# Kernel tuning notes

Hardware: AMD Instinct MI355X
Metric: run time of the kernel (lower is better)

Reference implementation:

```python
import jax, jax.numpy as jnp
from jax import lax

D_MODEL = 1024
BATCH = 1
SEQ = 16384
DEPTH = 4

PLE_DIM = 256
SC_WIDTH = 512
SC_CONV = 3
GLA_HEADS = 4
GLA_DK = 64
GLA_DV = 128
GLA_GATE_RANK = 16
GLA_TAU = 16.0
GLA_CHUNK = 64
MLA_HEADS = 4
MLA_NOPE = 128
MLA_ROPE = 64
MLA_V = 128
MLA_Q_RANK = 256
MLA_KV_RANK = 128
ROPE_THETA = 10000.0
Q_BLOCK = 128
N_GROUPS = 8
EXPERTS_PER_GROUP = 8
N_EXPERTS = N_GROUPS * EXPERTS_PER_GROUP
TOP_K = 2
EXPERT_HIDDEN = 256
MOE_BLOCK = 128
DN_ALPHA = (2 * DEPTH) ** 0.25
DN_BETA = (8 * DEPTH) ** -0.25
LN_EPS = 1e-5
RMS_EPS = 1e-6

GLA_QK = GLA_HEADS * GLA_DK
GLA_VW = GLA_HEADS * GLA_DV
MLA_QK = MLA_NOPE + MLA_ROPE
MLA_VW = MLA_HEADS * MLA_V
IN_SPLIT_SIZES = (SC_WIDTH, SC_WIDTH, SC_WIDTH,
                  GLA_QK, GLA_QK, GLA_VW, GLA_GATE_RANK, GLA_VW,
                  MLA_Q_RANK, MLA_KV_RANK, MLA_ROPE,
                  D_MODEL, D_MODEL, D_MODEL)
IN_WIDTH = 3 * SC_WIDTH + 2 * GLA_QK + 2 * GLA_VW + GLA_GATE_RANK + MLA_Q_RANK + MLA_KV_RANK + MLA_ROPE + 3 * D_MODEL
BR_WIDTH = SC_WIDTH + GLA_VW + MLA_VW


def _split_points():
    pts, acc = [], 0
    for s in IN_SPLIT_SIZES[:-1]:
        acc += s
        pts.append(acc)
    return pts


def layer_norm(x, g, b):
    xf = x.astype(jnp.float32)
    mu = jnp.mean(xf, axis=-1, keepdims=True)
    xc = xf - mu
    var = jnp.mean(xc * xc, axis=-1, keepdims=True)
    return (xc * lax.rsqrt(var + LN_EPS) * g + b).astype(x.dtype)


def rms_norm(x, g):
    xf = x.astype(jnp.float32)
    return (xf * lax.rsqrt(jnp.mean(xf * xf, axis=-1, keepdims=True) + RMS_EPS) * g).astype(x.dtype)


def rope_tables(positions, dim):
    inv = 1.0 / (ROPE_THETA ** (jnp.arange(0, dim, 2, dtype=jnp.float32) / dim))
    ang = positions.astype(jnp.float32)[..., None] * inv
    return jnp.cos(ang), jnp.sin(ang)


def apply_rope(x, cos, sin):
    xf = x.astype(jnp.float32)
    x1, x2 = jnp.split(xf, 2, axis=-1)
    c, s = cos[:, :, None, :], sin[:, :, None, :]
    return jnp.concatenate([x1 * c - x2 * s, x1 * s + x2 * c], axis=-1).astype(x.dtype)


def short_gated_conv(b_gate, c_gate, xv, w_conv):
    u = c_gate * xv
    y = lax.conv_general_dilated(u, w_conv[:, None, :].astype(u.dtype), window_strides=(1,),
                                 padding=[(SC_CONV - 1, 0)],
                                 dimension_numbers=('NWC', 'WIO', 'NWC'),
                                 feature_group_count=u.shape[-1])
    return b_gate * y


def gla_chunked(q, k, v, log_a, r, norm_g):
    B, S, _ = q.shape
    C, N, H = GLA_CHUNK, S // GLA_CHUNK, GLA_HEADS
    f32 = jnp.float32
    qf = q.astype(f32).reshape(B, N, C, H, GLA_DK) * (GLA_DK ** -0.5)
    kf = k.astype(f32).reshape(B, N, C, H, GLA_DK)
    vf = v.astype(f32).reshape(B, N, C, H, GLA_DV)
    g = log_a.astype(f32).reshape(B, N, C, H, GLA_DK)
    b = jnp.cumsum(g, axis=2)
    b_last = b[:, :, -1]
    q_e = qf * jnp.exp(b)
    k_e = kf * jnp.exp(-b)
    k_t = kf * jnp.exp(b_last[:, :, None] - b)
    causal = jnp.tril(jnp.ones((C, C), dtype=bool))
    a = jnp.einsum('bnihd,bnjhd->bnhij', q_e, k_e)
    a = jnp.where(causal, a, 0.0)
    o_intra = jnp.einsum('bnhij,bnjhe->bnihe', a, vf)
    kv = jnp.einsum('bnjhd,bnjhe->bnhde', k_t, vf)
    decay = jnp.exp(b_last)

    def step(state, inp):
        kv_n, d_n = inp
        return d_n[..., None] * state + kv_n, state

    _, s_prev = lax.scan(step, jnp.zeros((B, H, GLA_DK, GLA_DV), f32),
                         (jnp.moveaxis(kv, 1, 0), jnp.moveaxis(decay, 1, 0)))
    s_prev = jnp.moveaxis(s_prev, 0, 1)
    o_inter = jnp.einsum('bnihd,bnhde->bnihe', q_e, s_prev)
    o = (o_intra + o_inter).reshape(B, S, H, GLA_DV)
    o = rms_norm(o, norm_g) * jax.nn.silu(r.astype(f32).reshape(B, S, H, GLA_DV))
    return o.reshape(B, S, GLA_VW).astype(v.dtype)


def causal_block_attention(q, k, v):
    B, S, H, Dh = q.shape
    nqb = S // Q_BLOCK
    scale = Dh ** -0.5
    qb = jnp.moveaxis(q.reshape(B, nqb, Q_BLOCK, H, Dh), 1, 0)
    k_pos = jnp.arange(S)

    def one_block(args):
        q_blk, blk = args
        s = jnp.einsum('bqhd,bkhd->bhqk', q_blk, k, preferred_element_type=jnp.float32) * scale
        q_pos = blk * Q_BLOCK + jnp.arange(Q_BLOCK)
        s = jnp.where(k_pos[None, :] <= q_pos[:, None], s, -jnp.inf)
        pr = jax.nn.softmax(s, axis=-1)
        return jnp.einsum('bhqk,bkhd->bqhd', pr.astype(v.dtype), v)

    out = lax.map(one_block, (qb, jnp.arange(nqb)))
    return jnp.moveaxis(out, 0, 1).reshape(B, S, H, v.shape[-1])


def mla(c_q, c_kv, k_rope_raw, q_norm_g, kv_norm_g, w_uq, w_ukv, cos, sin):
    B, S, _ = c_q.shape
    H = MLA_HEADS
    q = (rms_norm(c_q, q_norm_g) @ w_uq).reshape(B, S, H, MLA_QK)
    q_nope, q_rope = q[..., :MLA_NOPE], q[..., MLA_NOPE:]
    kv = (rms_norm(c_kv, kv_norm_g) @ w_ukv).reshape(B, S, H, MLA_NOPE + MLA_V)
    k_nope, v = kv[..., :MLA_NOPE], kv[..., MLA_NOPE:]
    q_rope = apply_rope(q_rope, cos, sin)
    k_rope = apply_rope(k_rope_raw[:, :, None, :], cos, sin)
    q = jnp.concatenate([q_nope, q_rope], axis=-1)
    k = jnp.concatenate([k_nope, jnp.broadcast_to(k_rope, (B, S, H, MLA_ROPE))], axis=-1)
    return causal_block_attention(q, k, v).reshape(B, S, MLA_VW)


def hier_moe(x, w_grp, b_grp, w_exp, b_exp, w_gate, w_up, w_down):
    B, S, D = x.shape
    T = B * S
    xt = x.reshape(T, D)
    grp_logits = (xt @ w_grp).astype(jnp.float32) + b_grp
    grp_prob = jax.nn.softmax(grp_logits, axis=-1)
    g_top = jnp.argmax(grp_logits, axis=-1)
    p_g = jnp.take_along_axis(grp_prob, g_top[:, None], axis=1)[:, 0]
    exp_logits = jnp.einsum('td,dge->tge', xt, w_exp).astype(jnp.float32) + b_exp
    sel = jnp.take_along_axis(exp_logits, g_top[:, None, None], axis=1)[:, 0]
    top_vals, top_idx = lax.top_k(sel, TOP_K)
    weights = p_g[:, None] * jax.nn.softmax(top_vals, axis=-1)
    expert_id = g_top[:, None] * EXPERTS_PER_GROUP + top_idx

    A = T * TOP_K
    flat_e = expert_id.reshape(A).astype(jnp.int32)
    order = jnp.argsort(flat_e)
    sorted_e = flat_e[order]
    counts = jnp.zeros((N_EXPERTS,), jnp.int32).at[flat_e].add(1)
    padded = (counts + MOE_BLOCK - 1) // MOE_BLOCK * MOE_BLOCK
    pad_end = jnp.cumsum(padded)
    pad_start = pad_end - padded
    start = jnp.cumsum(counts) - counts
    dest = pad_start[sorted_e] + jnp.arange(A, dtype=jnp.int32) - start[sorted_e]
    nb = -(-A // MOE_BLOCK) + N_EXPERTS
    row_token = jnp.full((nb * MOE_BLOCK,), T, jnp.int32).at[dest].set((order // TOP_K).astype(jnp.int32))
    block_expert = jnp.minimum(jnp.searchsorted(pad_end, jnp.arange(nb) * MOE_BLOCK, side='right'),
                               N_EXPERTS - 1)
    x_pad = jnp.concatenate([xt, jnp.zeros((1, D), xt.dtype)], axis=0)

    def run_block(args):
        tok, e = args
        xb = x_pad[tok]
        h = jax.nn.silu(xb @ w_gate[e]) * (xb @ w_up[e])
        return h @ w_down[e]

    y_rows = lax.map(run_block, (row_token.reshape(nb, MOE_BLOCK), block_expert))
    y_rows = y_rows.reshape(nb * MOE_BLOCK, D)
    y_assign = jnp.zeros((A, D), y_rows.dtype).at[order].set(y_rows[dest])
    y = jnp.sum(y_assign.reshape(T, TOP_K, D).astype(jnp.float32) * weights[..., None], axis=1)
    return y.reshape(B, S, D).astype(x.dtype)


def setup_inputs(seed: int = 0) -> dict:
    key = jax.random.key(seed)
    ks = iter(jax.random.split(key, 32))
    f32 = jnp.float32

    def nrm(shape, fan_in, scale=1.0):
        return jax.random.normal(next(ks), shape, f32) * (scale * fan_in ** -0.5)

    def gain(shape):
        return 1.0 + 0.02 * jax.random.normal(next(ks), shape, f32)

    def bias(shape):
        return 0.01 * jax.random.normal(next(ks), shape, f32)

    L = DEPTH
    return {
        "x": jax.random.normal(next(ks), (BATCH, SEQ, D_MODEL), f32),
        "p": jax.random.normal(next(ks), (DEPTH, BATCH, SEQ, PLE_DIM), f32),
        "positions": jnp.broadcast_to(jnp.arange(SEQ, dtype=jnp.int32)[None, :], (BATCH, SEQ)),
        "ln0_g": gain((D_MODEL,)),
        "ln0_b": bias((D_MODEL,)),
        "w_in": nrm((L, D_MODEL, IN_WIDTH), D_MODEL),
        "w_conv": nrm((L, SC_CONV, SC_WIDTH), SC_CONV),
        "w_gla_gate": nrm((L, GLA_GATE_RANK, GLA_QK), GLA_GATE_RANK),
        "b_gla_gate": bias((L, GLA_QK)),
        "gla_norm_g": gain((L, GLA_DV)),
        "mla_q_norm_g": gain((L, MLA_Q_RANK)),
        "mla_kv_norm_g": gain((L, MLA_KV_RANK)),
        "w_uq": nrm((L, MLA_Q_RANK, MLA_HEADS * MLA_QK), MLA_Q_RANK),
        "w_ukv": nrm((L, MLA_KV_RANK, MLA_HEADS * (MLA_NOPE + MLA_V)), MLA_KV_RANK),
        "w_br": nrm((L, BR_WIDTH, D_MODEL), SC_WIDTH, DN_BETA),
        "w_o": nrm((L, D_MODEL, D_MODEL), D_MODEL, DN_BETA),
        "ln1_g": gain((L, D_MODEL)),
        "ln1_b": bias((L, D_MODEL)),
        "w_grp": nrm((L, D_MODEL, N_GROUPS), D_MODEL),
        "b_grp": bias((L, N_GROUPS)),
        "w_exp": nrm((L, D_MODEL, N_GROUPS, EXPERTS_PER_GROUP), D_MODEL),
        "b_exp": bias((L, N_GROUPS, EXPERTS_PER_GROUP)),
        "w_gate": nrm((L, N_EXPERTS, D_MODEL, EXPERT_HIDDEN), D_MODEL),
        "w_up": nrm((L, N_EXPERTS, D_MODEL, EXPERT_HIDDEN), D_MODEL, DN_BETA),
        "w_down": nrm((L, N_EXPERTS, EXPERT_HIDDEN, D_MODEL), EXPERT_HIDDEN, DN_BETA),
        "ln2_g": gain((L, D_MODEL)),
        "ln2_b": bias((L, D_MODEL)),
        "w_ple_gate": nrm((L, D_MODEL, D_MODEL), D_MODEL),
        "b_ple_gate": bias((L, D_MODEL)),
        "w_ple_up": nrm((L, PLE_DIM, D_MODEL), PLE_DIM, DN_BETA),
        "ln3_g": gain((L, D_MODEL)),
        "ln3_b": bias((L, D_MODEL)),
    }


def reference(x, p, positions, ln0_g, ln0_b, w_in, w_conv, w_gla_gate, b_gla_gate, gla_norm_g,
              mla_q_norm_g, mla_kv_norm_g, w_uq, w_ukv, w_br, w_o, ln1_g, ln1_b,
              w_grp, b_grp, w_exp, b_exp, w_gate, w_up, w_down, ln2_g, ln2_b,
              w_ple_gate, b_ple_gate, w_ple_up, ln3_g, ln3_b):
    cos, sin = rope_tables(positions, MLA_ROPE)
    split_pts = _split_points()
    x = layer_norm(x, ln0_g, ln0_b)
    for i in range(DEPTH):
        h = x @ w_in[i]
        (a_b, a_c, a_x, gq, gk, gv, g_lr, g_r, c_q, c_kv, k_rope,
         gt_a, gt_b, gt_c) = jnp.split(h, split_pts, axis=-1)
        y_a = short_gated_conv(a_b, a_c, a_x, w_conv[i])
        log_a = jax.nn.log_sigmoid((g_lr @ w_gla_gate[i]).astype(jnp.float32) + b_gla_gate[i]) / GLA_TAU
        y_b = gla_chunked(gq, gk, gv, log_a, g_r, gla_norm_g[i])
# ... rest of the reference not shown
```

## Files before the change

kernel.hip:

```cpp
#include <hip/hip_runtime.h>
#include <hip/hip_bf16.h>
#include <stdint.h>

constexpr int T = 16384, D = 1024, DEPTH = 4, PLE = 256;
constexpr int NE = 64, EH = 256;
constexpr int INW = 6608;
constexpr int O_GV = 2048;
constexpr float DN_ALPHA = 1.681792830507429f;
constexpr int LCAP = 32768;
#define LAS __attribute__((address_space(3)))
typedef unsigned short bf16_t;
typedef short bf16x8 __attribute__((ext_vector_type(8)));
typedef float f32x4 __attribute__((ext_vector_type(4)));
typedef float f32x16 __attribute__((ext_vector_type(16)));
typedef unsigned u32x4 __attribute__((ext_vector_type(4)));
typedef unsigned u32x2 __attribute__((ext_vector_type(2)));
typedef float f32x2 __attribute__((ext_vector_type(2)));
constexpr int NBLK = 256, NTHR = 512;
constexpr int STAGE_BYTES = 131072, LDS_BYTES = 147456 + 512, XBW_OFF = 147456 + 256;
constexpr int HW = 6144;
constexpr int H_AB = 0, H_AC = 512, H_AX = 1024, H_GQ = 1536, H_GK = 1792, H_GR = 2048, H_CQ = 2560, H_CKV = 2816, H_KR = 2944, H_GLR = 3008, H_GTA = 3072, H_GTB = 4096, H_GTC = 5120;

__device__ __forceinline__ unsigned cvt_pk_bf16(float lo, float hi) { unsigned r; asm volatile("v_cvt_pk_bf16_f32 %0, %1, %2" : "=v"(r) : "v"(lo), "v"(hi)); return r; }
constexpr int WTAB_OFF = 147456;
// ... 155 lines not shown
    return 3536 + (s - 3072); } };
struct MapOff { int off; __device__ __forceinline__ int operator()(int s) const { return off + s; } };struct MegaP {
    const float* w_in; bf16_t* Wb_in; bf16_t* Wb_gv; const bf16_t* Xb; bf16_t* Hp; bf16_t* GVt; float* ssq_q; float* ssq_kv;
};
struct SchedIn : ge::NoCarry {
    const char* Xb; const char* Wm; const char* Wg; int c, G, gv;
    __device__ __forceinline__ bool next(int i, ge::Unit& u) const {
        const int L = i * G + c;
        if (gv) { if (L >= 128) return false; u.g = 0; u.pm = L >> 1; u.pn = 8 + (L & 1); return true; }
        if (L >= 1536) return false;
        if (L < 1408) { u.g = 0; ge::tile_order(L, 64, 22, u.pm, u.pn); if (u.pn >= 8) u.pn += 2; } else { u.g = 1; const int l = L - 1408; u.pm = l & 1; u.pn = l >> 1; }
        return true; }
    __device__ __forceinline__ const char* aptr(const ge::Unit& u) const { return u.g == 0 ? Xb + (size_t)u.pm * 256 * D * 2 : Wg + (size_t)u.pm * 256 * D * 2; }
    __device__ __forceinline__ const char* bptr(const ge::Unit& u) const { return u.g == 0 ? Wm + (size_t)u.pn * 256 * D * 2 : Xb + (size_t)u.pn * 256 * D * 2; }
};
template <int GV> struct EpiIn {
    bf16_t* Hp; bf16_t* GVt; float* ssq_q; float* ssq_kv;
    __device__ __forceinline__ void operator()(ge::Acc& acc, const ge::Unit& u, int wr, int wc, int fr, int fq) const {
        if (GV == 0 || (GV == 2 && u.g == 0)) {
            const int row0 = u.pm * 256 + wr * 64 + fr, col0 = u.pn * 256 + wc * 32 + 8 * fq;
            const bool sg = u.pn >= 12;
#pragma unroll
            for (int ai = 0; ai < 2; ++ai)
#pragma unroll
                for (int m = 0; m < 4; ++m) { const int row = row0 + ai * 128 + m * 16; bf16_t* rp = Hp + (size_t)row * HW + col0;
                    float sq0 = 0.f, sq1 = 0.f;
#pragma unroll
                    for (int bj = 0; bj < 2; ++bj) { f32x4 v0 = acc[ai][bj][m][0], v1 = acc[ai][bj][m][1];
                        if (sg) {
#pragma unroll
                            for (int j = 0; j < 4; ++j) { v0[j] = frcp(1.f + __expf(-v0[j])); v1[j] = frcp(1.f + __expf(-v1[j])); } }
                        const float s = v0[0] * v0[0] + v0[1] * v0[1] + v0[2] * v0[2] + v0[3] * v0[3] + v1[0] * v1[0] + v1[1] * v1[1] + v1[2] * v1[2] + v1[3] * v1[3];
                        if (bj == 0) sq0 = s; else sq1 = s;
                        u32x4 o = {cvt_pk_bf16(v0[0], v0[1]), cvt_pk_bf16(v0[2], v0[3]), cvt_pk_bf16(v1[0], v1[1]), cvt_pk_bf16(v1[2], v1[3])};
                        *(u32x4*)(rp + bj * 128) = o; }
                    if (u.pn == 10 || u.pn == 11) {
                        float s = (u.pn == 10) ? (sq0 + sq1) : sq0;
                        { const int ln = fq * 16 + fr; s += shx(s, 16, ln); s += shx(s, 32, ln); }
                        if (fq == 0) { float* dst = (u.pn == 10 ? ssq_q : ssq_kv); dst[(size_t)wc * T + row] = s; } } }
        } else {
#pragma unroll
            for (int ai = 0; ai < 2; ++ai)
#pragma unroll
                for (int m = 0; m < 4; ++m) { const int r = u.pm * 256 + ai * 128 + wr * 64 + m * 16 + fr, h = r >> 7, e = r & 127;
#pragma unroll
                    for (int bj = 0; bj < 2; ++bj) { const int t0 = u.pn * 256 + bj * 128 + wc * 32 + 8 * fq;
                        const int chunk = t0 >> 6, p0 = (t0 & 48) + ((t0 & 8) >> 1);
                        bf16_t* base = GVt + ((size_t)(chunk * 4 + h) * 128 + e) * 64;
                        const f32x4 v0 = acc[ai][bj][m][0], v1 = acc[ai][bj][m][1];
                        u32x2 o0 = {cvt_pk_bf16(v0[0], v0[1]), cvt_pk_bf16(v0[2], v0[3])}, o1 = {cvt_pk_bf16(v1[0], v1[1]), cvt_pk_bf16(v1[2], v1[3])};
                        *(u32x2*)(base + p0) = o0; *(u32x2*)(base + p0 + 8) = o1; } }
        }
    }
};
constexpr float QSCALE = 0.07216878364870322f * 1.4426950408889634f;
struct MapQ { __device__ __forceinline__ int operator()(int s) const {
    if (s < 512) return (s >> 7) * 192 + (s & 127);
    const int s2 = s - 512, bj = s2 >> 7, w = s2 & 127; return (w >> 5) * 192 + 128 + bj * 32 + (w & 31); } };
struct MapKV { int voff; __device__ __forceinline__ int operator()(int s) const { return (s >> 7) * 256 + voff + (s & 127); } };

struct MlaP {
    const float* w_uq; const float* w_ukv; const float* qn_g; const float* kvn_g;
    bf16_t* Wb_uq; bf16_t* Wb_uk; bf16_t* Wb_uv;
    const bf16_t* Hp; const float* ssq_q; const float* ssq_kv; const float* cs; const float* sn;
    bf16_t* Qb; bf16_t* KnImg; bf16_t* VtImg; bf16_t* KrImg; float* Opart; float* MLpart; float* Yc;
};
__device__ __forceinline__ float rstd4(const float* ssq, int row, float invw) {
    const float s = (ssq[row] + ssq[T + row]) + (ssq[2 * T + row] + ssq[3 * T + row]); return rsqrtf(s * invw + 1e-6f); }

template <int mode> struct SchedMla : ge::NoCarry { const char* A; const char* B; int c, G;
    __device__ __forceinline__ bool next(int i, ge::Unit& u) const {
        if (c < 0) return false;
        const int L = i * G + c; u.g = mode;
        if (mode == 0) { if (L >= 192) return false; u.pm = L / 3; u.pn = L % 3; }
        else if (mode == 1) { if (L >= 128) return false; u.pm = L >> 1; u.pn = L & 1; }
        else { if (L >= 128) return false; u.pm = L & 1; u.pn = L >> 1; }
        return true; }
    __device__ __forceinline__ const char* aptr(const ge::Unit& u) const { return mode == 2 ? A + (size_t)u.pm * 256 * 256 * 2 : A + (size_t)u.pm * 256 * HW * 2; }
    __device__ __forceinline__ const char* bptr(const ge::Unit& u) const { return mode == 2 ? B + (size_t)u.pn * 256 * HW * 2 : B + (size_t)u.pn * 256 * 256 * 2; }
};
template <int MODE> struct EpiMla { MlaP p;
    __device__ __forceinline__ void operator()(ge::Acc& acc, const ge::Unit& u, int wr, int wc, int fr, int fq) const {
        if constexpr (MODE == 0) {
#pragma unroll
            for (int ai = 0; ai < 2; ++ai)
#pragma unroll
                for (int m = 0; m < 4; ++m) { asm volatile("" ::: "memory"); const int t = u.pm * 256 + ai * 128 + wr * 64 + m * 16 + fr; const float rs = rstd4(p.ssq_q, t, 1.f / 256.f) * QSCALE;
                    if (u.pn < 2) {
#pragma unroll
                        for (int bj = 0; bj < 2; ++bj) { const int c0 = u.pn * 256 + bj * 128 + wc * 32 + 8 * fq, head = c0 >> 7, dim = c0 & 127;
                            const f32x4 v0 = acc[ai][bj][m][0] * rs, v1 = acc[ai][bj][m][1] * rs;
                            u32x4 o = {cvt_pk_bf16(v0[0], v0[1]), cvt_pk_bf16(v0[2], v0[3]), cvt_pk_bf16(v1[0], v1[1]), cvt_pk_bf16(v1[2], v1[3])};
                            *(u32x4*)(p.Qb + (size_t)t * 768 + head * 192 + dim) = o; }
                    } else { const int head = wc, i0 = 8 * fq;
                        float o1[8], o2[8];
#pragma unroll
                        for (int n = 0; n < 2; ++n) { const f32x4 c4 = *(const f32x4*)(p.cs + (size_t)t * 32 + i0 + 4 * n), s4 = *(const f32x4*)(p.sn + (size_t)t * 32 + i0 + 4 * n);
#pragma unroll
                            for (int j = 0; j < 4; ++j) { const float x1 = acc[ai][0][m][n][j] * rs, x2 = acc[ai][1][m][n][j] * rs; o1[4 * n + j] = x1 * c4[j] - x2 * s4[j]; o2[4 * n + j] = x1 * s4[j] + x2 * c4[j]; } }
                        u32x4 a = {cvt_pk_bf16(o1[0], o1[1]), cvt_pk_bf16(o1[2], o1[3]), cvt_pk_bf16(o1[4], o1[5]), cvt_pk_bf16(o1[6], o1[7])};
                        u32x4 b = {cvt_pk_bf16(o2[0], o2[1]), cvt_pk_bf16(o2[2], o2[3]), cvt_pk_bf16(o2[4], o2[5]), cvt_pk_bf16(o2[6], o2[7])};
                        *(u32x4*)(p.Qb + (size_t)t * 768 + head * 192 + 128 + i0) = a; *(u32x4*)(p.Qb + (size_t)t * 768 + head * 192 + 160 + i0) = b; } }
        } else if constexpr (MODE == 1) {
#pragma unroll
            for (int ai = 0; ai < 2; ++ai)
#pragma unroll
                for (int m = 0; m < 4; ++m) { asm volatile("" ::: "memory"); const int t = u.pm * 256 + ai * 128 + wr * 64 + m * 16 + fr; const float rs = rstd4(p.ssq_kv, t, 1.f / 128.f);
                    const int tile = t >> 6, key = t & 63;
#pragma unroll
                    for (int bj = 0; bj < 2; ++bj) { const int c0 = u.pn * 256 + bj * 128 + wc * 32 + 8 * fq, head = c0 >> 7, chunk = (c0 & 127) >> 3;
                        const f32x4 v0 = acc[ai][bj][m][0] * rs, v1 = acc[ai][bj][m][1] * rs;
                        u32x4 o = {cvt_pk_bf16(v0[0], v0[1]), cvt_pk_bf16(v0[2], v0[3]), cvt_pk_bf16(v1[0], v1[1]), cvt_pk_bf16(v1[2], v1[3])};
                        *(u32x4*)((char*)p.KnImg + ((size_t)(head * 256 + tile) * 16384) + key * 256 + ((chunk ^ (key & 15)) << 4)) = o; } }
        } else {
#pragma unroll
            for (int bj = 0; bj < 2; ++bj) { const int t0 = u.pn * 256 + bj * 128 + wc * 32 + 8 * fq;
                float rs[8];
#pragma unroll
                for (int j = 0; j < 8; ++j) rs[j] = rstd4(p.ssq_kv, t0 + j, 1.f / 128.f);
                const int tile = t0 >> 6, p0 = (t0 & 48) + ((t0 & 8) >> 1);
#pragma unroll
                for (int ai = 0; ai < 2; ++ai)
#pragma unroll
                    for (int m = 0; m < 4; ++m) { asm volatile("" ::: "memory"); const int r = u.pm * 256 + ai * 128 + wr * 64 + m * 16 + fr, head = r >> 7, d = r & 127;
                        char* base = (char*)p.VtImg + ((size_t)(head * 256 + tile) * 16384) + d * 128;
                        const f32x4 v0 = acc[ai][bj][m][0], v1 = acc[ai][bj][m][1];
                        u32x2 o0 = {cvt_pk_bf16(v0[0] * rs[0], v0[1] * rs[1]), cvt_pk_bf16(v0[2] * rs[2], v0[3] * rs[3])};
                        u32x2 o1 = {cvt_pk_bf16(v1[0] * rs[4], v1[1] * rs[5]), cvt_pk_bf16(v1[2] * rs[6], v1[3] * rs[7])};
                        const int sw = (d >> 1) & 7, pa = p0, pb = p0 + 8;
                        *(u32x2*)(base + (((pa >> 3) ^ sw) << 4) + (pa & 7) * 2) = o0;
                        *(u32x2*)(base + (((pb >> 3) ^ sw) << 4) + (pb & 7) * 2) = o1; } }
        }
    }
};
__device__ __forceinline__ void kr_phase(const MlaP& p, int gtid, int gthreads) {
    for (int idx = gtid; idx < T * 4; idx += gthreads) { const int t = idx >> 2, c = idx & 3, i0 = 8 * c;
        const u32x4 a = *(const u32x4*)(p.Hp + (size_t)t * HW + H_KR + i0), b = *(const u32x4*)(p.Hp + (size_t)t * HW + H_KR + 32 + i0);
        float o1[8], o2[8];
#pragma unroll
        for (int n = 0; n < 2; ++n) { const f32x4 c4 = *(const f32x4*)(p.cs + (size_t)t * 32 + i0 + 4 * n), s4 = *(const f32x4*)(p.sn + (size_t)t * 32 + i0 + 4 * n);
#pragma unroll
            for (int j = 0; j < 4; ++j) { const int e = 4 * n + j; const unsigned wa = a[e >> 1], wb = b[e >> 1];
                const float x1 = (e & 1) ? bfhi(wa) : bflo(wa), x2 = (e & 1) ? bfhi(wb) : bflo(wb);
                o1[e] = x1 * c4[j] - x2 * s4[j]; o2[e] = x1 * s4[j] + x2 * c4[j]; } }
        u32x4 oa = {cvt_pk_bf16(o1[0], o1[1]), cvt_pk_bf16(o1[2], o1[3]), cvt_pk_bf16(o1[4], o1[5]), cvt_pk_bf16(o1[6], o1[7])};
        u32x4 ob = {cvt_pk_bf16(o2[0], o2[1]), cvt_pk_bf16(o2[2], o2[3]), cvt_pk_bf16(o2[4], o2[5]), cvt_pk_bf16(o2[6], o2[7])};
        const int tile = t >> 6, key = t & 63, sw = (key >> 1) & 7;
        char* base = (char*)p.KrImg + (size_t)tile * 8192 + key * 128;
        *(u32x4*)(base + ((c ^ sw) << 4)) = oa; *(u32x4*)(base + (((c + 4) ^ sw) << 4)) = ob; }
}
constexpr int ATT_STEPS = 130;
__device__ __forceinline__ void attn_item(LAS unsigned char* lds, const MlaP& p, int head, int b, int j0, int j1, int slot) {
    const int tid = tid_now(), wid = __builtin_amdgcn_readfirstlane(tid >> 6), lane = tid & 63, q = lane & 31, hh = lane >> 5;
    const int trow = b * 256 + wid * 32 + q;
    bf16x8 qf[12];
    { const bf16_t* qp = p.Qb + (size_t)trow * 768 + head * 192 + 8 * hh;
#pragma unroll
      for (int s = 0; s < 12; ++s) qf[s] = *(const bf16x8*)(qp + 16 * s); }
    f32x16 O[4];
#pragma unroll
    for (int d = 0; d < 4; ++d)
#pragma unroll
        for (int r = 0; r < 16; ++r) O[d][r] = 0.f;
    float m_run = -1e30f, l_run = 0.f;
    const char* knb = (const char*)p.KnImg + (size_t)head * 256 * 16384; const char* vtb = (const char*)p.VtImg + (size_t)head * 256 * 16384; const char* krb = (const char*)p.KrImg;
    const unsigned lo = (unsigned)lane * 16u;
#define AT_ISSUE(j, bi) do { const unsigned _bo = (unsigned)(bi) * 40960u; \
        __builtin_amdgcn_global_load_lds((const unsigned*)(knb + (size_t)(j) * 16384 + (wid * 2) * 1024 + lo), (LAS unsigned*)(lds + _bo + (wid * 2) * 1024), 16, 0, 0); \
        __builtin_amdgcn_global_load_lds((const unsigned*)(knb + (size_t)(j) * 16384 + (wid * 2 + 1) * 1024 + lo), (LAS unsigned*)(lds + _bo + (wid * 2 + 1) * 1024), 16, 0, 0); \
        __builtin_amdgcn_global_load_lds((const unsigned*)(krb + (size_t)(j) * 8192 + wid * 1024 + lo), (LAS unsigned*)(lds + _bo + 16384 + wid * 1024), 16, 0, 0); \
        __builtin_amdgcn_global_load_lds((const unsigned*)(vtb + (size_t)(j) * 16384 + (wid * 2) * 1024 + lo), (LAS unsigned*)(lds + _bo + 24576 + (wid * 2) * 1024), 16, 0, 0); \
        __builtin_amdgcn_global_load_lds((const unsigned*)(vtb + (size_t)(j) * 16384 + (wid * 2 + 1) * 1024 + lo), (LAS unsigned*)(lds + _bo + 24576 + (wid * 2 + 1) * 1024), 16, 0, 0); } while (0)
    const int kn_off0 = q * 256, kn_sw = q & 15, kr_off0 = q * 128, kr_sw = (q >> 1) & 7;
    const int vt_sw = (q >> 1) & 7;
    constexpr float THR = 8.f;
    AT_ISSUE(j0, 0);
    if (j0 + 1 < j1) AT_ISSUE(j0 + 1, 1);
    bool first = true;
    for (int j = j0; j < j1; ++j) {
        const int cur = (j - j0) % 3;
        if (j + 1 < j1) asm volatile("s_waitcnt vmcnt(5)" ::: "memory"); else asm volatile("s_waitcnt vmcnt(0)" ::: "memory");
        __builtin_amdgcn_s_barrier(); asm volatile("" ::: "memory");
        if (j + 2 < j1) AT_ISSUE(j + 2, (j + 2 - j0) % 3);
        const int jj = j - 4 * b;
        if (!(jj >= 0 && 64 * jj > 32 * wid + 31)) {
            LAS unsigned char* bb = lds + cur * 40960;
            const float mref = first ? 0.f : m_run;
            f32x16 S0, S1;
#pragma unroll
            for (int r = 0; r < 16; ++r) { S0[r] = -mref; S1[r] = -mref; }
#pragma unroll
            for (int s = 0; s < 8; ++s) {
                const bf16x8 k0 = *(const LAS bf16x8*)(bb + kn_off0 + (((2 * s + hh) ^ kn_sw) << 4));
                const bf16x8 k1 = *(const LAS bf16x8*)(bb + 8192 + kn_off0 + (((2 * s + hh) ^ kn_sw) << 4));
                S0 = __builtin_amdgcn_mfma_f32_32x32x16_bf16(k0, qf[s], S0, 0, 0, 0);
                S1 = __builtin_amdgcn_mfma_f32_32x32x16_bf16(k1, qf[s], S1, 0, 0, 0); }
#pragma unroll
            for (int s = 0; s < 4; ++s) {
                const bf16x8 k0 = *(const LAS bf16x8*)(bb + 16384 + kr_off0 + (((2 * s + hh) ^ kr_sw) << 4));
                const bf16x8 k1 = *(const LAS bf16x8*)(bb + 16384 + 4096 + kr_off0 + (((2 * s + hh) ^ kr_sw) << 4));
                S0 = __builtin_amdgcn_mfma_f32_32x32x16_bf16(k0, qf[8 + s], S0, 0, 0, 0);
                S1 = __builtin_amdgcn_mfma_f32_32x32x16_bf16(k1, qf[8 + s], S1, 0, 0, 0); }
            if (jj >= 0) {
                const int dq = wid * 32 + q - 64 * jj - 4 * hh;
                const float NEG = -__builtin_inff();
#pragma unroll
                for (int r = 0; r < 16; ++r) { const int c = (r & 3) + 8 * (r >> 2);
                    if (c > dq) S0[r] = NEG;
                    if (c + 32 > dq) S1[r] = NEG; } }
            float mx = S0[0];
#pragma unroll
            for (int r = 1; r < 16; ++r) mx = fmaxf(mx, S0[r]);
#pragma unroll
            for (int r = 0; r < 16; ++r) mx = fmaxf(mx, S1[r]);
            { auto rr = __builtin_amdgcn_permlane32_swap(__float_as_uint(mx), __float_as_uint(mx), false, false); mx = fmaxf(__uint_as_float(rr[0]), __uint_as_float(rr[1])); }
            float alpha = 1.f;
            if (first || !__all(mx <= THR)) {
                const float mn = fmaxf(m_run, mref + mx), sh = mn - mref;
                alpha = __builtin_amdgcn_exp2f(m_run - mn); m_run = mn;
#pragma unroll
                for (int r = 0; r < 16; ++r) { S0[r] -= sh; S1[r] -= sh; }
#pragma unroll
                for (int d = 0; d < 4; ++d)
#pragma unroll
                    for (int r = 0; r < 16; ++r) O[d][r] *= alpha;
                first = false;
            }
            float sum = 0.f;
#pragma unroll
            for (int r = 0; r < 16; ++r) { S0[r] = __builtin_amdgcn_exp2f(S0[r]); S1[r] = __builtin_amdgcn_exp2f(S1[r]); sum += S0[r] + S1[r]; }
            l_run = l_run * alpha + sum;
            bf16x8 pf[4];
#pragma unroll
            for (int h2 = 0; h2 < 2; ++h2) {
                u32x4 a = {cvt_pk_bf16(S0[8 * h2 + 0], S0[8 * h2 + 1]), cvt_pk_bf16(S0[8 * h2 + 2], S0[8 * h2 + 3]), cvt_pk_bf16(S0[8 * h2 + 4], S0[8 * h2 + 5]), cvt_pk_bf16(S0[8 * h2 + 6], S0[8 * h2 + 7])};
                u32x4 c = {cvt_pk_bf16(S1[8 * h2 + 0], S1[8 * h2 + 1]), cvt_pk_bf16(S1[8 * h2 + 2], S1[8 * h2 + 3]), cvt_pk_bf16(S1[8 * h2 + 4], S1[8 * h2 + 5]), cvt_pk_bf16(S1[8 * h2 + 6], S1[8 * h2 + 7])};
                pf[h2] = *(bf16x8*)&a; pf[2 + h2] = *(bf16x8*)&c; }
#pragma unroll
            for (int d = 0; d < 4; ++d) {
#pragma unroll
                for (int s2 = 0; s2 < 4; ++s2) {
                    const bf16x8 vf = *(const LAS bf16x8*)(bb + 24576 + (d * 32 + q) * 128 + (((2 * s2 + hh) ^ vt_sw) << 4));
                    O[d] = __builtin_amdgcn_mfma_f32_32x32x16_bf16(vf, pf[s2], O[d], 0, 0, 0); } }
        }
    }
    asm volatile("" ::: "memory"); __builtin_amdgcn_s_barrier(); asm volatile("" ::: "memory");
#undef AT_ISSUE
    { auto rr = __builtin_amdgcn_permlane32_swap(__float_as_uint(l_run), __float_as_uint(l_run), false, false); l_run = __uint_as_float(rr[0]) + __uint_as_float(rr[1]); }
    bf16_t* op = (bf16_t*)p.Opart + ((size_t)slot * 256 + wid * 32 + q) * 128 + 4 * hh;
#pragma unroll
    for (int d = 0; d < 4; ++d)
#pragma unroll
        for (int g = 0; g < 4; ++g) { u32x2 v = {cvt_pk_bf16(O[d][4 * g], O[d][4 * g + 1]), cvt_pk_bf16(O[d][4 * g + 2], O[d][4 * g + 3])}; *(u32x2*)(op + d * 32 + g * 8) = v; }
    if (hh == 0) { float* ml = p.MLpart + ((size_t)slot * 256 + wid * 32 + q) * 2; ml[0] = m_run; ml[1] = l_run; }
}
__device__ __forceinline__ void attn_phase(LAS unsigned char* lds, const MlaP& p, int c) {
    const int head = c >> 6, cc = c & 63, pp = cc >> 1, bl = 63 - pp, nl = 4 * (64 - pp);
    if ((cc & 1) == 0) attn_item(lds, p, head, bl, 0, ATT_STEPS, 2 * c);
    else { attn_item(lds, p, head, bl, ATT_STEPS, nl, 2 * c); attn_item(lds, p, head, pp, 0, 4 * (pp + 1), 2 * c + 1); }
}
struct GlaP {
    const bf16_t* Hp; const bf16_t* GVt; const float* wg; const float* bg; const float* ng; const float* wconv;
    bf16_t* QE; float* OI; float* kvT; float* decay; bf16_t* spT; bf16_t* Yab; bf16_t* Ybb; bf16_t* Ycb;
    const float* Opart; const float* MLpart;
};
__device__ __forceinline__ int pos16(int i) { return (i & 48) | ((i & 4) << 1) | ((i & 8) >> 1) | (i & 3); }
__device__ __forceinline__ void gla_g1(LAS unsigned char* lds, const GlaP& p, int c, int G) {
    const int tid = tid_now(), wid = __builtin_amdgcn_readfirstlane(tid >> 6), lane = tid & 63, l31 = lane & 31, hh = lane >> 5;
    LAS float* bsm = (LAS float*)lds; LAS float* gtot = (LAS float*)(lds + 17408); LAS float* blast = (LAS float*)(lds + 19456);
    LAS unsigned char* qeL = lds + 20480; LAS unsigned char* keL = lds + 28672; LAS unsigned char* ktL = lds + 36864;
    const int eb = wid & 3, hb = wid >> 2;
    for (int u = c; u < 1024; u += G) {
        const int n = u >> 2, h = u & 3;
        bf16x8 vf[4];
        { const bf16_t* vp = p.GVt + ((size_t)u * 128 + eb * 32 + l31) * 64 + 8 * hh;
#pragma unroll
          for (int s4 = 0; s4 < 4; ++s4) vf[s4] = *(const bf16x8*)(vp + 16 * s4); }
        { const int d = tid & 63, g = tid >> 6;
          float w[16];
#pragma unroll
          for (int r = 0; r < 16; ++r) w[r] = p.wg[r * 256 + h * 64 + d];
          const float bias = p.bg[h * 64 + d];
          float cs[8]; float run = 0.f;
#pragma unroll
          for (int k = 0; k < 8; ++k) { const int i = 8 * g + k;
              const u32x4 g0 = *(const u32x4*)(p.Hp + (size_t)(64 * n + i) * HW + H_GLR), g1 = *(const u32x4*)(p.Hp + (size_t)(64 * n + i) * HW + H_GLR + 8);
              float la = bias;
#pragma unroll
              for (int r = 0; r < 4; ++r) { la += bflo(g0[r]) * w[2 * r] + bfhi(g0[r]) * w[2 * r + 1]; la += bflo(g1[r]) * w[8 + 2 * r] + bfhi(g1[r]) * w[8 + 2 * r + 1]; }
              const float ls = (fminf(la, 0.f) - __logf(1.f + __expf(-fabsf(la)))) * (1.f / 16.f);
              run += ls; cs[k] = run; }
          gtot[g * 64 + d] = run;
          __syncthreads();
          float pre = 0.f, tot = 0.f;
#pragma unroll
          for (int gg = 0; gg < 8; ++gg) { const float v = gtot[gg * 64 + d]; tot += v; if (gg < g) pre += v; }
#pragma unroll
          for (int k = 0; k < 8; ++k) bsm[(8 * g + k) * 68 + d] = pre + cs[k];
          if (g == 0) { blast[d] = tot; p.decay[(size_t)u * 64 + d] = __expf(tot); } }
        __syncthreads();
        { const int i = tid >> 3, cc = tid & 7, d0 = 8 * cc; const size_t t = (size_t)64 * n + i;
          const u32x4 qv = *(const u32x4*)(p.Hp + t * HW + H_GQ + h * 64 + d0), kv = *(const u32x4*)(p.Hp + t * HW + H_GK + h * 64 + d0);
          float b[8], bl[8];
          { const f32x4 b0 = *(const LAS f32x4*)(bsm + i * 68 + d0), b1 = *(const LAS f32x4*)(bsm + i * 68 + d0 + 4), l0 = *(const LAS f32x4*)(blast + d0), l1 = *(const LAS f32x4*)(blast + d0 + 4);
#pragma unroll
            for (int j = 0; j < 4; ++j) { b[j] = b0[j]; b[4 + j] = b1[j]; bl[j] = l0[j]; bl[4 + j] = l1[j]; } }
          float qe[8], ke[8], kt[8];
#pragma unroll
          for (int j = 0; j < 8; ++j) { const float qq = (j & 1) ? bfhi(qv[j >> 1]) : bflo(qv[j >> 1]), kk = (j & 1) ? bfhi(kv[j >> 1]) : bflo(kv[j >> 1]);
              qe[j] = qq * 0.125f * __expf(b[j]); ke[j] = kk * __expf(-b[j]); kt[j] = kk * __expf(bl[j] - b[j]); }
          const u32x4 qo = {cvt_pk_bf16(qe[0], qe[1]), cvt_pk_bf16(qe[2], qe[3]), cvt_pk_bf16(qe[4], qe[5]), cvt_pk_bf16(qe[6], qe[7])};
          const u32x4 ko = {cvt_pk_bf16(ke[0], ke[1]), cvt_pk_bf16(ke[2], ke[3]), cvt_pk_bf16(ke[4], ke[5]), cvt_pk_bf16(ke[6], ke[7])};
          const int sw = (i >> 1) & 7;
          *(LAS u32x4*)(qeL + i * 128 + ((cc ^ sw) << 4)) = qo; *(LAS u32x4*)(keL + i * 128 + ((cc ^ sw) << 4)) = ko;
          *(u32x4*)(p.QE + t * 256 + h * 64 + d0) = qo;
          const int pi = pos16(i);
#pragma unroll
          for (int j = 0; j < 8; ++j) { const int d = d0 + j; const unsigned pk = cvt_pk_bf16(kt[j], 0.f);
              *(LAS unsigned short*)(ktL + d * 128 + (((pi >> 3) ^ ((d >> 1) & 7)) << 4) + (pi & 7) * 2) = (unsigned short)pk; } }
        __syncthreads();
        { f32x16 OT, KV;
#pragma unroll
          for (int r = 0; r < 16; ++r) { OT[r] = 0.f; KV[r] = 0.f; }
          const int sw = (l31 >> 1) & 7;
#pragma unroll
          for (int jb = 0; jb < 2; ++jb) {
              if (jb <= hb) {
                  f32x16 Sc;
#pragma unroll
                  for (int r = 0; r < 16; ++r) Sc[r] = 0.f;
#pragma unroll
                  for (int s = 0; s < 4; ++s) {
                      const bf16x8 ka = *(const LAS bf16x8*)(keL + (32 * jb + l31) * 128 + (((2 * s + hh) ^ sw) << 4));
                      const bf16x8 qb = *(const LAS bf16x8*)(qeL + (32 * hb + l31) * 128 + (((2 * s + hh) ^ sw) << 4));
                      Sc = __builtin_amdgcn_mfma_f32_32x32x16_bf16(ka, qb, Sc, 0, 0, 0); }
                  if (jb == hb) {
#pragma unroll
                      for (int r = 0; r < 16; ++r) { const int j = (r & 3) + 8 * (r >> 2) + 4 * hh; if (j > l31) Sc[r] = 0.f; } }
#pragma unroll
                  for (int h2 = 0; h2 < 2; ++h2) {
                      u32x4 a = {cvt_pk_bf16(Sc[8 * h2 + 0], Sc[8 * h2 + 1]), cvt_pk_bf16(Sc[8 * h2 + 2], Sc[8 * h2 + 3]), cvt_pk_bf16(Sc[8 * h2 + 4], Sc[8 * h2 + 5]), cvt_pk_bf16(Sc[8 * h2 + 6], Sc[8 * h2 + 7])};
                      OT = __builtin_amdgcn_mfma_f32_32x32x16_bf16(vf[2 * jb + h2], *(bf16x8*)&a, OT, 0, 0, 0); } } }
#pragma unroll
          for (int s4 = 0; s4 < 4; ++s4) {
              const bf16x8 kb = *(const LAS bf16x8*)(ktL + (32 * hb + l31) * 128 + (((2 * s4 + hh) ^ sw) << 4));
              KV = __builtin_amdgcn_mfma_f32_32x32x16_bf16(vf[s4], kb, KV, 0, 0, 0); }
          float* oi = p.OI + ((size_t)u * 8 + wid) * 1024 + lane;
#pragma unroll
          for (int r = 0; r < 16; ++r) oi[r * 64] = OT[r];
          float* kp = p.kvT + (size_t)u * 8192 + 32 * hb + l31;
#pragma unroll
          for (int r = 0; r < 16; ++r) { const int e = 32 * eb + (r & 3) + 8 * (r >> 2) + 4 * hh; kp[e * 64] = KV[r]; } }
        __syncthreads();
    }
}
__device__ __forceinline__ void gla_g2(LAS unsigned char* lds, const GlaP& p, int c) {
    const int tid = tid_now(), el = tid & 127, seg = tid >> 7;
    const int idx = c * 128 + el, h = idx >> 13, ed = idx & 8191, d = idx & 63;
    LAS float* segS = (LAS float*)lds; LAS float* segD = (LAS float*)(lds + 2048);
    float st = 0.f, dp = 1.f;
    for (int n0 = seg * 64; n0 < seg * 64 + 64; n0 += 16) {
        float kv[16], dc[16];
#pragma unroll
        for (int k = 0; k < 16; ++k) { const size_t u = (size_t)(n0 + k) * 4 + h; kv[k] = p.kvT[u * 8192 + ed]; dc[k] = p.decay[u * 64 + d]; }
#pragma unroll
        for (int k = 0; k < 16; ++k) { st = fmaf(dc[k], st, kv[k]); dp *= dc[k]; }
    }
    __syncthreads();
    segS[seg * 128 + el] = st; segD[seg * 128 + el] = dp;
    __syncthreads();
    st = 0.f;
    for (int s2 = 0; s2 < seg; ++s2) st = fmaf(segD[s2 * 128 + el], st, segS[s2 * 128 + el]);
    for (int n0 = seg * 64; n0 < seg * 64 + 64; n0 += 16) {
        float kv[16], dc[16];
#pragma unroll
        for (int k = 0; k < 16; ++k) { const size_t u = (size_t)(n0 + k) * 4 + h; kv[k] = p.kvT[u * 8192 + ed]; dc[k] = p.decay[u * 64 + d]; }
#pragma unroll
        for (int k = 0; k < 16; ++k) { const size_t u = (size_t)(n0 + k) * 4 + h; p.spT[u * 8192 + ed] = (bf16_t)(cvt_pk_bf16(st, 0.f) & 0xffffu); st = fmaf(dc[k], st, kv[k]); }
    }
    __syncthreads();
}
__device__ __forceinline__ void gla_g3(LAS unsigned char* lds, const GlaP& p, int c, int G) {
    const int tid = tid_now(), wid = __builtin_amdgcn_readfirstlane(tid >> 6), lane = tid & 63, l31 = lane & 31, hh = lane >> 5;
    LAS float* red = (LAS float*)lds;
    const int eb = wid & 3, ib = wid >> 2;
    struct In { f32x16 oi; bf16x8 sp[4], qe[4]; u32x2 rv[4]; };
    auto load = [&](int u, In& x) __attribute__((always_inline)) {
        const int n = u >> 2, h = u & 3; const size_t t = (size_t)64 * n + 32 * ib + l31;
        const float* oi = p.OI + ((size_t)u * 8 + wid) * 1024 + lane;
#pragma unroll
        for (int r = 0; r < 16; ++r) x.oi[r] = oi[r * 64];
        const bf16_t* sp = p.spT + ((size_t)u * 128 + 32 * eb + l31) * 64 + 8 * hh; const bf16_t* qp = p.QE + t * 256 + h * 64 + 8 * hh;
#pragma unroll
        for (int s = 0; s < 4; ++s) { x.sp[s] = *(const bf16x8*)(sp + 16 * s); x.qe[s] = *(const bf16x8*)(qp + 16 * s); }
#pragma unroll
        for (int g = 0; g < 4; ++g) x.rv[g] = *(const u32x2*)(p.Hp + t * HW + H_GR + h * 128 + 32 * eb + 8 * g + 4 * hh);
    };
    In cur, nxt;
    if (c < 1024) load(c, cur);
    for (int u = c; u < 1024; u += G) {
// ... 649 lines not shown
```

Before: 6.060 ms.

## Skew MLA attention warp groups so QK and softmax-PV phases interleave across waves

The attention inner loop is split into a QK stage and a softmax/PV stage. Warp group 1 runs one step behind, doing the previous tile's softmax and PV before the current QK. This is meant to overlap MFMA-heavy QK in some waves with exp/VALU-heavy softmax in others. The V buffers become a separate 4-deep ring so that a V tile stays resident until the lagging group consumes it. In exchange the code is more complex, the LDS layout changes, and S0/S1 stay live across iterations, which raises register pressure.

```diff
diff --git a/kernel.hip b/kernel.hip
--- a/kernel.hip
+++ b/kernel.hip
@@ -331,6 +331,7 @@
 constexpr int ATT_STEPS = 130;
 __device__ __forceinline__ void attn_item(LAS unsigned char* lds, const MlaP& p, int head, int b, int j0, int j1, int slot) {
     const int tid = tid_now(), wid = __builtin_amdgcn_readfirstlane(tid >> 6), lane = tid & 63, q = lane & 31, hh = lane >> 5;
+    const int grp = wid >> 2, n = j1 - j0;
     const int trow = b * 256 + wid * 32 + q;
     bf16x8 qf[12];
     { const bf16_t* qp = p.Qb + (size_t)trow * 768 + head * 192 + 8 * hh;
@@ -344,28 +345,23 @@
     float m_run = -1e30f, l_run = 0.f;
     const char* knb = (const char*)p.KnImg + (size_t)head * 256 * 16384; const char* vtb = (const char*)p.VtImg + (size_t)head * 256 * 16384; const char* krb = (const char*)p.KrImg;
     const unsigned lo = (unsigned)lane * 16u;
-#define AT_ISSUE(j, bi) do { const unsigned _bo = (unsigned)(bi) * 40960u; \
-        __builtin_amdgcn_global_load_lds((const unsigned*)(knb + (size_t)(j) * 16384 + (wid * 2) * 1024 + lo), (LAS unsigned*)(lds + _bo + (wid * 2) * 1024), 16, 0, 0); \
-        __builtin_amdgcn_global_load_lds((const unsigned*)(knb + (size_t)(j) * 16384 + (wid * 2 + 1) * 1024 + lo), (LAS unsigned*)(lds + _bo + (wid * 2 + 1) * 1024), 16, 0, 0); \
-        __builtin_amdgcn_global_load_lds((const unsigned*)(krb + (size_t)(j) * 8192 + wid * 1024 + lo), (LAS unsigned*)(lds + _bo + 16384 + wid * 1024), 16, 0, 0); \
-        __builtin_amdgcn_global_load_lds((const unsigned*)(vtb + (size_t)(j) * 16384 + (wid * 2) * 1024 + lo), (LAS unsigned*)(lds + _bo + 24576 + (wid * 2) * 1024), 16, 0, 0); \
-        __builtin_amdgcn_global_load_lds((const unsigned*)(vtb + (size_t)(j) * 16384 + (wid * 2 + 1) * 1024 + lo), (LAS unsigned*)(lds + _bo + 24576 + (wid * 2 + 1) * 1024), 16, 0, 0); } while (0)
-    const int kn_off0 = q * 256, kn_sw = q & 15, kr_off0 = q * 128, kr_sw = (q >> 1) & 7;
-    const int vt_sw = (q >> 1) & 7;
+    constexpr int KB = 24576, VOFF = 3 * KB, VB = 16384;
+#define AT_ISSUE(k) do { const unsigned _ko = (unsigned)((k) % 3) * KB, _vo = VOFF + (unsigned)((k) & 3) * VB; const size_t _j = (size_t)(j0 + (k)); \
+        __builtin_amdgcn_global_load_lds((const unsigned*)(knb + _j * 16384 + (wid * 2) * 1024 + lo), (LAS unsigned*)(lds + _ko + (wid * 2) * 1024), 16, 0, 0); \
+        __builtin_amdgcn_global_load_lds((const unsigned*)(knb + _j * 16384 + (wid * 2 + 1) * 1024 + lo), (LAS unsigned*)(lds + _ko + (wid * 2 + 1) * 1024), 16, 0, 0); \
+        __builtin_amdgcn_global_load_lds((const unsigned*)(krb + _j * 8192 + wid * 1024 + lo), (LAS unsigned*)(lds + _ko + 16384 + wid * 1024), 16, 0, 0); \
+        __builtin_amdgcn_global_load_lds((const unsigned*)(vtb + _j * 16384 + (wid * 2) * 1024 + lo), (LAS unsigned*)(lds + _vo + (wid * 2) * 1024), 16, 0, 0); \
+        __builtin_amdgcn_global_load_lds((const unsigned*)(vtb + _j * 16384 + (wid * 2 + 1) * 1024 + lo), (LAS unsigned*)(lds + _vo + (wid * 2 + 1) * 1024), 16, 0, 0); } while (0)
+#define AT_TOP(k) do { if ((k) + 1 < n) asm volatile("s_waitcnt vmcnt(5)" ::: "memory"); else asm volatile("s_waitcnt vmcnt(0)" ::: "memory"); \
+        __builtin_amdgcn_s_barrier(); asm volatile("" ::: "memory"); if ((k) + 2 < n) AT_ISSUE((k) + 2); } while (0)
+    const int kn_off0 = q * 256, kn_sw = q & 15, kr_off0 = q * 128, kr_sw = (q >> 1) & 7, vt_sw = (q >> 1) & 7;
     constexpr float THR = 8.f;
-    AT_ISSUE(j0, 0);
-    if (j0 + 1 < j1) AT_ISSUE(j0 + 1, 1);
-    bool first = true;
-    for (int j = j0; j < j1; ++j) {
-        const int cur = (j - j0) % 3;
-        if (j + 1 < j1) asm volatile("s_waitcnt vmcnt(5)" ::: "memory"); else asm volatile("s_waitcnt vmcnt(0)" ::: "memory");
-        __builtin_amdgcn_s_barrier(); asm volatile("" ::: "memory");
-        if (j + 2 < j1) AT_ISSUE(j + 2, (j + 2 - j0) % 3);
-        const int jj = j - 4 * b;
-        if (!(jj >= 0 && 64 * jj > 32 * wid + 31)) {
-            LAS unsigned char* bb = lds + cur * 40960;
+    f32x16 S0, S1; bool sval = false, first = true; int sjj = 0, sk = 0;
+    auto QK = [&](int k) __attribute__((always_inline)) {
+        const int jj = j0 + k - 4 * b; sjj = jj; sk = k; sval = !(jj >= 0 && 64 * jj > 32 * wid + 31);
+        if (sval) {
+            LAS unsigned char* bb = lds + (k % 3) * KB;
             const float mref = first ? 0.f : m_run;
-            f32x16 S0, S1;
 #pragma unroll
             for (int r = 0; r < 16; ++r) { S0[r] = -mref; S1[r] = -mref; }
 #pragma unroll
@@ -379,9 +375,14 @@
                 const bf16x8 k0 = *(const LAS bf16x8*)(bb + 16384 + kr_off0 + (((2 * s + hh) ^ kr_sw) << 4));
                 const bf16x8 k1 = *(const LAS bf16x8*)(bb + 16384 + 4096 + kr_off0 + (((2 * s + hh) ^ kr_sw) << 4));
                 S0 = __builtin_amdgcn_mfma_f32_32x32x16_bf16(k0, qf[8 + s], S0, 0, 0, 0);
-                S1 = __builtin_amdgcn_mfma_f32_32x32x16_bf16(k1, qf[8 + s], S1, 0, 0, 0); }
-            if (jj >= 0) {
-                const int dq = wid * 32 + q - 64 * jj - 4 * hh;
+                S1 = __builtin_amdgcn_mfma_f32_32x32x16_bf16(k1, qf[8 + s], S1, 0, 0, 0); } }
+    };
+    auto SMPV = [&]() __attribute__((always_inline)) {
+        if (sval) {
+            LAS unsigned char* vb = lds + VOFF + (sk & 3) * VB;
+            const float mref = first ? 0.f : m_run;
+            if (sjj >= 0) {
+                const int dq = wid * 32 + q - 64 * sjj - 4 * hh;
                 const float NEG = -__builtin_inff();
 #pragma unroll
                 for (int r = 0; r < 16; ++r) { const int c = (r & 3) + 8 * (r >> 2);
@@ -419,12 +420,23 @@
             for (int d = 0; d < 4; ++d) {
 #pragma unroll
                 for (int s2 = 0; s2 < 4; ++s2) {
-                    const bf16x8 vf = *(const LAS bf16x8*)(bb + 24576 + (d * 32 + q) * 128 + (((2 * s2 + hh) ^ vt_sw) << 4));
+                    const bf16x8 vf = *(const LAS bf16x8*)(vb + (d * 32 + q) * 128 + (((2 * s2 + hh) ^ vt_sw) << 4));
                     O[d] = __builtin_amdgcn_mfma_f32_32x32x16_bf16(vf, pf[s2], O[d], 0, 0, 0); } }
         }
+    };
+    AT_ISSUE(0);
+    if (n > 1) AT_ISSUE(1);
+    if (grp == 0) {
+#pragma unroll 1
+        for (int k = 0; k < n; ++k) { AT_TOP(k); QK(k); SMPV(); }
+    } else {
+#pragma unroll 1
+        for (int k = 0; k < n; ++k) { AT_TOP(k); SMPV(); QK(k); }
+        SMPV();
     }
     asm volatile("" ::: "memory"); __builtin_amdgcn_s_barrier(); asm volatile("" ::: "memory");
 #undef AT_ISSUE
+#undef AT_TOP
     { auto rr = __builtin_amdgcn_permlane32_swap(__float_as_uint(l_run), __float_as_uint(l_run), false, false); l_run = __uint_as_float(rr[0]) + __uint_as_float(rr[1]); }
     bf16_t* op = (bf16_t*)p.Opart + ((size_t)slot * 256 + wid * 32 + q) * 128 + 4 * hh;
 #pragma unroll
```

After: 6.042 ms (median of 2 runs). Within noise of the previous version (-0.3%).
